# Kernel optimization log

Measured on AMD Instinct MI355X. Metric: run time of the kernel, lower is better.

Reference implementation:

```python
import math, functools
import jax, jax.numpy as jnp
from jax import lax
import numpy as np

D_MODEL = 2048
BATCH = 2
SEQ = 8192
DEPTH = 1
DEC_BATCH = 128
DEC_SEQ = 4
PAST_LEN = 16384

N_BRANCH = 3
BR_W = 1024
GDN_H = 8
GDN_DK = 128
GDN_DV = 128
GDN_QK = GDN_H * GDN_DK
GDN_W = GDN_H * GDN_DV
GDN_CONV_CH = 2 * GDN_QK + GDN_W
CONV_W = 4
GDN_CHUNK = 64
SWA_H = 16
SWA_KV = 2
SWA_G = SWA_H // SWA_KV
SWA_DH = 64
SWA_QW = SWA_H * SWA_DH
SWA_KVW = SWA_KV * SWA_DH
WINDOW = 128
N_BUCKETS = 32
MAX_DISTANCE = 128
N_MEM = 256
MEM_H = 4
MEM_DH = 256
MEM_W = MEM_H * MEM_DH
NORM_EPS = 1e-6
IN_SIZES = (GDN_QK, GDN_QK, GDN_W, GDN_W, GDN_H, GDN_H,
            SWA_QW, SWA_KVW, SWA_KVW, SWA_QW,
            MEM_W, MEM_W,
            N_BRANCH * D_MODEL)
IN_COLS = sum(IN_SIZES)


def rmsnorm(x, w):
    xf = x.astype(jnp.float32)
    y = xf * lax.rsqrt(jnp.mean(xf * xf, axis=-1, keepdims=True) + NORM_EPS)
    return (y * w.astype(jnp.float32)).astype(x.dtype)


def l2norm(x):
    return x * lax.rsqrt(jnp.sum(x * x, axis=-1, keepdims=True) + NORM_EPS)


def t5_bucket(dist):
    n = jnp.maximum(dist, 0)
    max_exact = N_BUCKETS // 2
    nf = jnp.maximum(n, 1).astype(jnp.float32)
    large = max_exact + (jnp.log(nf / max_exact) / math.log(MAX_DISTANCE / max_exact)
                         * (N_BUCKETS - max_exact)).astype(jnp.int32)
    large = jnp.minimum(large, N_BUCKETS - 1)
    return jnp.where(n < max_exact, n, large)


def rel_bias_logits(dist, table):
    bias = table.astype(jnp.float32)[t5_bucket(dist)]
    return jnp.moveaxis(bias, -1, 0).reshape(SWA_KV, SWA_G, dist.shape[0], dist.shape[1])


def sink_softmax(logits, sink):
    m = jnp.maximum(jnp.max(logits, axis=-1, keepdims=True), sink)
    p = jnp.exp(logits - m)
    return p / (jnp.sum(p, axis=-1, keepdims=True) + jnp.exp(sink - m))


def causal_conv(x, prefix, w):
    L = x.shape[1]
    xp = jnp.concatenate([prefix.astype(x.dtype), x], axis=1)
    y = sum(xp[:, j:j + L] * w[j] for j in range(CONV_W))
    return y, xp[:, xp.shape[1] - (CONV_W - 1):]


def gated_delta_chunked(q, k, v, g, beta, s0):
    B, L, H, dk = q.shape
    dv = v.shape[-1]
    C = math.gcd(L, GDN_CHUNK)
    N = L // C

    def blocks(t):
        return jnp.moveaxis(t.reshape(B, N, C, H, -1), 3, 1)

    q, k, v = blocks(q), blocks(k), blocks(v)
    g = blocks(g[..., None])[..., 0]
    beta = blocks(beta[..., None])[..., 0]
    gc = jnp.cumsum(g, axis=-1)
    idx = jnp.arange(C)
    causal = idx[:, None] >= idx[None, :]
    decay = jnp.exp(jnp.where(causal, gc[..., :, None] - gc[..., None, :], -jnp.inf))
    k_beta = k * beta[..., None]
    a_strict = jnp.where(idx[:, None] > idx[None, :],
                         jnp.einsum('bhncd,bhnsd->bhncs', k_beta, k) * decay, 0.0)
    rhs = jnp.concatenate([v * beta[..., None], k_beta * jnp.exp(gc)[..., None]], axis=-1)
    sol = lax.linalg.triangular_solve(a_strict + jnp.eye(C, dtype=a_strict.dtype), rhs,
                                      left_side=True, lower=True, unit_diagonal=True)
    u, w = sol[..., :dv], sol[..., dv:]
    att = jnp.einsum('bhncd,bhnsd->bhncs', q, k) * decay
    q_dec = q * jnp.exp(gc)[..., None]
    k_tail = k * jnp.exp(gc[..., -1:] - gc)[..., None]
    g_tot = jnp.exp(gc[..., -1])

    def step(S, inp):
        qd, kt, uu, ww, aa, gt = inp
        v_new = uu - jnp.einsum('bhcd,bhde->bhce', ww, S)
        o = jnp.einsum('bhcd,bhde->bhce', qd, S) + jnp.einsum('bhcs,bhse->bhce', aa, v_new)
        S = S * gt[..., None, None] + jnp.einsum('bhcd,bhce->bhde', kt, v_new)
        return S, o

    xs = tuple(jnp.moveaxis(t, 2, 0) for t in (q_dec, k_tail, u, w, att, g_tot))
    s_fin, o = lax.scan(step, s0, xs)
    o = jnp.moveaxis(jnp.moveaxis(o, 0, 2), 1, 3).reshape(B, L, H, dv)
    return o, s_fin


def gdn_branch(gq, gk, gv, gz, gb, ga, conv_prefix, s0, conv_w, a_log, dt_bias, norm_w):
    B, L, _ = gq.shape
    qkv = jnp.concatenate([gq, gk, gv], axis=-1)
    conv, conv_new = causal_conv(qkv, conv_prefix, conv_w)
    conv = jax.nn.silu(conv.astype(jnp.float32))
    q = conv[..., :GDN_QK].reshape(B, L, GDN_H, GDN_DK)
    k = conv[..., GDN_QK:2 * GDN_QK].reshape(B, L, GDN_H, GDN_DK)
    v = conv[..., 2 * GDN_QK:].reshape(B, L, GDN_H, GDN_DV)
    q = l2norm(q) * (GDN_DK ** -0.5)
    k = l2norm(k)
    beta = jax.nn.sigmoid(gb.astype(jnp.float32))
    g = -jnp.exp(a_log.astype(jnp.float32)) * jax.nn.softplus(
        ga.astype(jnp.float32) + dt_bias.astype(jnp.float32))
    o, s_new = gated_delta_chunked(q, k, v, g, beta, s0.astype(jnp.float32))
    o = o * lax.rsqrt(jnp.mean(o * o, axis=-1, keepdims=True) + NORM_EPS) * norm_w.astype(jnp.float32)
    o = o * jax.nn.silu(gz.astype(jnp.float32).reshape(B, L, GDN_H, GDN_DV))
    return o.reshape(B, L, GDN_W).astype(gq.dtype), s_new.astype(s0.dtype), conv_new


def swa_prompt(q, k, v, sinks, table):
    B, L, _, _ = q.shape
    nb = L // WINDOW
    qb = q.reshape(B, nb, WINDOW, SWA_KV, SWA_G, SWA_DH)

    def with_prev(t):
        tb = t.reshape(B, nb, WINDOW, SWA_KV, SWA_DH)
        prev = jnp.pad(tb, ((0, 0), (1, 0), (0, 0), (0, 0), (0, 0)))[:, :-1]
        return jnp.concatenate([prev, tb], axis=2)

    kk, vv = with_prev(k), with_prev(v)
    qi = jnp.arange(WINDOW)[:, None] + WINDOW
    sj = jnp.arange(2 * WINDOW)[None, :]
    dist = qi - sj
    valid = (dist >= 0) & (dist < WINDOW)
    mask = valid[None] & ((jnp.arange(nb)[:, None, None] > 0) | (sj[None] >= WINDOW))
    logits = jnp.einsum('bnqkgd,bnskd->bnkgqs', qb, kk, preferred_element_type=jnp.float32)
    logits = logits * (SWA_DH ** -0.5) + rel_bias_logits(dist, table)
    logits = jnp.where(mask[None, :, None, None], logits, -jnp.inf)
    probs = sink_softmax(logits, sinks.astype(jnp.float32).reshape(SWA_KV, SWA_G, 1, 1))
    o = jnp.einsum('bnkgqs,bnskd->bnqkgd', probs.astype(v.dtype), vv)
    return o.reshape(B, L, SWA_QW), k[:, L - WINDOW:], v[:, L - WINDOW:]


def swa_sample(q, k, v, sinks, table, cache_k, cache_v):
    Bd, S, _, _ = q.shape
    Wb = cache_k.shape[1]
    kk = jnp.concatenate([cache_k.astype(k.dtype), k], axis=1)
    vv = jnp.concatenate([cache_v.astype(v.dtype), v], axis=1)
    dist = (Wb + jnp.arange(S))[:, None] - jnp.arange(Wb + S)[None, :]
    valid = (dist >= 0) & (dist < WINDOW)
    qg = q.reshape(Bd, S, SWA_KV, SWA_G, SWA_DH)
    logits = jnp.einsum('bqkgd,bskd->bkgqs', qg, kk, preferred_element_type=jnp.float32)
    logits = logits * (SWA_DH ** -0.5) + rel_bias_logits(dist, table)
    logits = jnp.where(valid, logits, -jnp.inf)
    probs = sink_softmax(logits, sinks.astype(jnp.float32).reshape(SWA_KV, SWA_G, 1, 1))
    o = jnp.einsum('bkgqs,bskd->bqkgd', probs.astype(v.dtype), vv)
    return o.reshape(Bd, S, SWA_QW), kk[:, S:], vv[:, S:]


def mem_kv(mem, norm_w, w_kv):
    B, M, _ = mem.shape
    kv = jnp.einsum('bmd,de->bme', rmsnorm(mem, norm_w), w_kv)
    return (kv[..., :MEM_W].reshape(B, M, MEM_H, MEM_DH),
            kv[..., MEM_W:].reshape(B, M, MEM_H, MEM_DH))


def mem_attend(q, mk, mv):
    B, L, _ = q.shape
    qh = q.reshape(B, L, MEM_H, MEM_DH)
    logits = jnp.einsum('blhd,bmhd->bhlm', qh, mk.astype(q.dtype),
                        preferred_element_type=jnp.float32) * (MEM_DH ** -0.5)
    probs = jax.nn.softmax(logits, axis=-1)
    o = jnp.einsum('bhlm,bmhd->blhd', probs.astype(q.dtype), mv.astype(q.dtype))
    return o.reshape(B, L, MEM_W)


def trunk_layer(x, conv_prefix, s0, swa_fn, mem_k, mem_v, norm_in, w_in, conv_w, a_log,
                dt_bias, gdn_norm, sinks, rel_table, w_branch, w_out):
    B, L, _ = x.shape
    xn = rmsnorm(x, norm_in)
    proj = jnp.einsum('bld,de->ble', xn, w_in)
    cuts = np.cumsum(IN_SIZES)[:-1].tolist()
    (gq, gk, gv, gz, gb, ga, sq, sk, sv, sz, mq, mz, mg) = jnp.split(proj, cuts, axis=-1)
    o_gdn, s_new, conv_new = gdn_branch(gq, gk, gv, gz, gb, ga, conv_prefix, s0,
                                        conv_w, a_log, dt_bias, gdn_norm)
    o_swa, k_win, v_win = swa_fn(sq.reshape(B, L, SWA_H, SWA_DH),
                                 sk.reshape(B, L, SWA_KV, SWA_DH),
                                 sv.reshape(B, L, SWA_KV, SWA_DH), sinks, rel_table)
    o_swa = o_swa * jax.nn.silu(sz)
    o_mem = mem_attend(mq, mem_k, mem_v) * jax.nn.silu(mz)
    gates = jax.nn.sigmoid(mg.astype(jnp.float32)).astype(x.dtype).reshape(B, L, N_BRANCH, D_MODEL)
    merged = sum(gates[:, :, n] * jnp.einsum('blc,cd->bld', o_n, w_branch[n])
                 for n, o_n in enumerate((o_gdn, o_swa, o_mem)))
    y = x + jnp.einsum('bld,de->ble', merged, w_out)
    return y, s_new, conv_new, k_win, v_win


def setup_inputs(seed: int = 0) -> dict:
    key = jax.random.key(seed)
    ks = jax.random.split(key, 24)
    f32 = jnp.float32

    def nrm(k, shape, scale):
        return jax.random.normal(k, shape, f32) * scale

    swa_buf = min(WINDOW, PAST_LEN)
    a_init = jax.random.uniform(ks[12], (DEPTH, GDN_H), f32, 1.0, 16.0)
    dt = jnp.exp(jax.random.uniform(ks[13], (DEPTH, GDN_H), f32, math.log(1e-3), math.log(1e-1)))
    return {
        'x_prompt': nrm(ks[0], (BATCH, SEQ, D_MODEL), 1.0),
        'x_sample': nrm(ks[1], (DEC_BATCH, DEC_SEQ, D_MODEL), 1.0),
        'state_gdn': nrm(ks[2], (DEPTH, DEC_BATCH, GDN_H, GDN_DK, GDN_DV), 0.3),
        'state_gdn_conv': nrm(ks[3], (DEPTH, DEC_BATCH, CONV_W - 1, GDN_CONV_CH), 1.0),
        'cache_swa_k': nrm(ks[4], (DEPTH, DEC_BATCH, swa_buf, SWA_KV, SWA_DH), 1.0),
        'cache_swa_v': nrm(ks[5], (DEPTH, DEC_BATCH, swa_buf, SWA_KV, SWA_DH), 1.0),
        'cache_mem_k': nrm(ks[6], (DEPTH, DEC_BATCH, N_MEM, MEM_H, MEM_DH), 1.0),
        'cache_mem_v': nrm(ks[7], (DEPTH, DEC_BATCH, N_MEM, MEM_H, MEM_DH), 1.0),
        'mem_prompt': nrm(ks[8], (BATCH, N_MEM, D_MODEL), 1.0),
        'norm_in': 1.0 + nrm(ks[9], (DEPTH, D_MODEL), 0.02),
        'w_in': nrm(ks[10], (DEPTH, D_MODEL, IN_COLS), D_MODEL ** -0.5),
        'gdn_conv_w': nrm(ks[11], (DEPTH, CONV_W, GDN_CONV_CH), CONV_W ** -0.5),
        'gdn_a_log': jnp.log(a_init),
        'gdn_dt_bias': dt + jnp.log(-jnp.expm1(-dt)),
        'gdn_norm': 1.0 + nrm(ks[14], (DEPTH, GDN_DV), 0.02),
        'swa_sinks': nrm(ks[15], (DEPTH, SWA_H), 0.5),
        'rel_bias': nrm(ks[16], (N_BUCKETS, SWA_H), 0.5),
# ... rest of the reference not shown
```

## Files before the change

kernel.hip:

```cpp
#include <hip/hip_runtime.h>
#include <hip/hip_cooperative_groups.h>
#include <cstdio>
#include <cstdint>
namespace cg = cooperative_groups;

#ifndef MK_N_LAUNCHES
#define MK_N_LAUNCHES 1
#endif

#define LAS __attribute__((address_space(3)))
typedef unsigned short bf16_t;
typedef short bf16x8 __attribute__((ext_vector_type(8)));
typedef float f32x4 __attribute__((ext_vector_type(4)));
typedef unsigned u32x4 __attribute__((ext_vector_type(4)));
typedef unsigned u32x2 __attribute__((ext_vector_type(2)));

constexpr int D = 2048, SEQ = 8192, MP = 2 * SEQ, MS = 512, M = MP + MS;
constexpr int IN_COLS = 14608;
constexpr int NIN = 58 * 256;
constexpr float EPS = 1e-6f;
__host__ __device__ __forceinline__ int win_src_col(int j) {
    if (j < 4096) return j;
    if (j < 5120) return 4112 + (j - 4096);
    if (j < 6144) return 5392 + (j - 5120);
// ... 559 lines not shown
    bf16_t* UT = (bf16_t*)(F.ws + WS_UT); bf16_t* SN = (bf16_t*)(F.ws + WS_SN);
    const float* DEC = (const float*)(F.ws + WS_DEC); const float* GT = (const float*)(F.ws + WS_GT);
    LAS bf16_t* SS = (LAS bf16_t*)F.lds;
    LAS bf16_t* VS = SS + 16 * 136;
    LAS bf16_t* VU = VS + 16 * 72;
    f32x4 Sacc = {0.f, 0.f, 0.f, 0.f};
    for (int e = F.tid; e < 16 * 136 / 2; e += NTHREADS) ((LAS unsigned*)SS)[e] = 0u;
    struct Ops { bf16x8 wf[4], kf[2]; u32x2 u2; f32x4 dec4; float gt; };
#define SCAN_LOAD(o, n_) do { const size_t ci__ = (size_t)bh * 128 + ((n_) < 128 ? (n_) : 127); \
        _Pragma("unroll") for (int s = 0; s < 2; ++s) o.kf[s] = *(const bf16x8*)(KT + ci__ * 8192 + (16 * w + c) * 64 + 32 * s + 8 * q); \
        o.gt = GT[ci__]; \
        if (w < 4) { _Pragma("unroll") for (int s = 0; s < 4; ++s) o.wf[s] = *(const bf16x8*)(NEGW + ci__ * 8192 + (16 * w + c) * 128 + 32 * s + 8 * q); \
            o.u2 = *(const u32x2*)(UT + ci__ * 8192 + (dvs + c) * 64 + 16 * w + 4 * q); o.dec4 = *(const f32x4*)(DEC + ci__ * 64 + 16 * w + 4 * q); } } while (0)
#define SCAN_STEP(o, n_) do { const size_t ci = (size_t)bh * 128 + (n_); \
        if (w < 4) { \
            f32x4 v = {bf2f(o.u2.x & 0xffffu), bf2f(o.u2.x >> 16), bf2f(o.u2.y & 0xffffu), bf2f(o.u2.y >> 16)}; \
            _Pragma("unroll") for (int s = 0; s < 4; ++s) { const bf16x8 sf = *(const LAS bf16x8*)(SS + c * 136 + 32 * s + 8 * q); v = mfma16(o.wf[s], sf, v); } \
            *(LAS u32x2*)(VU + c * 72 + 16 * w + 4 * q) = pack4(v); \
            const f32x4 vd = v * o.dec4; \
            *(LAS u32x2*)(VS + c * 72 + 16 * w + 4 * q) = pack4(vd); \
        } else if (w == 4) {   \
            _Pragma("unroll") for (int u = 0; u < 4; ++u) { const int p = lane + 64 * u, r = p >> 4, cc = p & 15; \
                *(u32x4*)(SN + ci * 16384 + (dvs + r) * 128 + cc * 8) = *(const LAS u32x4*)(SS + r * 136 + cc * 8); } \
        } \
        asm volatile("s_waitcnt lgkmcnt(0)" ::: "memory"); __builtin_amdgcn_s_barrier(); asm volatile("" ::: "memory"); \
        Sacc = Sacc * o.gt; \
        _Pragma("unroll") for (int s = 0; s < 2; ++s) { const bf16x8 vf = *(const LAS bf16x8*)(VS + c * 72 + 32 * s + 8 * q); Sacc = mfma16(o.kf[s], vf, Sacc); } \
        if (w == 5) {   \
            _Pragma("unroll") for (int u = 0; u < 2; ++u) { const int p = lane + 64 * u, r = p >> 3, cc = p & 7; \
                *(u32x4*)(UT + ci * 8192 + (dvs + r) * 64 + cc * 8) = *(const LAS u32x4*)(VU + r * 72 + cc * 8); } } \
        { const u32x2 sp = pack4(Sacc); *(LAS u32x2*)(SS + c * 136 + 16 * w + 4 * q) = sp; } \
        asm volatile("s_waitcnt lgkmcnt(0)" ::: "memory"); __builtin_amdgcn_s_barrier(); asm volatile("" ::: "memory"); } while (0)
    Ops o0, o1, o2, o3;
    SCAN_LOAD(o0, 0); SCAN_LOAD(o1, 1); SCAN_LOAD(o2, 2);
    asm volatile("s_waitcnt lgkmcnt(0)" ::: "memory"); __builtin_amdgcn_s_barrier(); asm volatile("" ::: "memory");
#pragma unroll 1
    for (int n0 = 0; n0 < 128; n0 += 4) {
        SCAN_LOAD(o3, n0 + 3); SCAN_STEP(o0, n0);
        SCAN_LOAD(o0, n0 + 4); SCAN_STEP(o1, n0 + 1);
        SCAN_LOAD(o1, n0 + 5); SCAN_STEP(o2, n0 + 2);
        SCAN_LOAD(o2, n0 + 6); SCAN_STEP(o3, n0 + 3);
    }
#undef SCAN_LOAD
#undef SCAN_STEP
    float* so = F.out + O_GSP + (size_t)bh * 16384;
#pragma unroll
    for (int r = 0; r < 4; ++r) so[(size_t)(16 * w + 4 * q + r) * 128 + dvs + c] = Sacc[r];
}

__device__ __forceinline__ void gdn_out_item(Frame& F, int item) {
    const int b = item >> 7, n = item & 127, row0 = b * SEQ + 64 * n, lane = F.lane, h = F.wave, c = lane & 15, q = lane >> 4;
    const size_t ci = (size_t)(b * 8 + h) * 128 + n;
    const bf16_t* QN = (const bf16_t*)((const unsigned char*)F.out + DO_QN);
    const bf16_t* SN = (const bf16_t*)(F.ws + WS_SN) + ci * 16384; const bf16_t* VNT = (const bf16_t*)(F.ws + WS_UT) + ci * 8192; const bf16_t* ATT = (const bf16_t*)(F.ws + WS_ATT) + ci * 4096;
    const float* GC = (const float*)(F.ws + WS_GC); const bf16_t* GZ = (const bf16_t*)(F.ws + WS_GZ); bf16_t* OG = (bf16_t*)(F.ws + WS_OG); const float* gn = F.in[I_GNORM];
    LAS bf16_t* ol = (LAS bf16_t*)(F.lds + h * 18432);
    bf16x8 qf[4][4], af[4][2]; float egc[4], ss[4];
#pragma unroll
    for (int it = 0; it < 4; ++it) { const int i = 16 * it + c; const size_t r = (size_t)row0 + i;
#pragma unroll
        for (int s = 0; s < 4; ++s) qf[it][s] = *(const bf16x8*)(QN + r * 1024 + h * 128 + 32 * s + 8 * q);
#pragma unroll
        for (int s = 0; s < 2; ++s) af[it][s] = *(const bf16x8*)(ATT + i * 64 + 32 * s + 8 * q);
        egc[it] = GC[r * 8 + h]; ss[it] = 0.f; }
#pragma unroll 1
    for (int dt = 0; dt < 8; ++dt) {
        bf16x8 sf[4], vf[2];
#pragma unroll
        for (int s = 0; s < 4; ++s) sf[s] = *(const bf16x8*)(SN + (16 * dt + c) * 128 + 32 * s + 8 * q);
#pragma unroll
        for (int s = 0; s < 2; ++s) vf[s] = *(const bf16x8*)(VNT + (16 * dt + c) * 64 + 32 * s + 8 * q);
#pragma unroll
        for (int it = 0; it < 4; ++it) {
            f32x4 a = {0.f, 0.f, 0.f, 0.f};
#pragma unroll
            for (int s = 0; s < 4; ++s) a = mfma16(sf[s], qf[it][s], a);
            a = a * egc[it];
#pragma unroll
            for (int s = 0; s < 2; ++s) a = mfma16(vf[s], af[it][s], a);
            ss[it] += (a[0] * a[0] + a[1] * a[1]) + (a[2] * a[2] + a[3] * a[3]);
            *(LAS u32x2*)(ol + (16 * it + c) * 136 + 16 * dt + 4 * q) = pack4(a);
        }
    }
    LAS float* rsl = (LAS float*)(ol + 64 * 136);
#pragma unroll
    for (int it = 0; it < 4; ++it) { float s = ss[it]; s += __shfl_xor(s, 16); s += __shfl_xor(s, 32); if (q == 0) rsl[16 * it + c] = rsqrtf(s * (1.f / 128.f) + EPS); }
    LDS_WAIT();
#pragma unroll 4
    for (int u = 0; u < 16; ++u) { const int p = lane + 64 * u, tk = p >> 4, ch = p & 15;
        const size_t o = ((size_t)row0 + tk) * 1024 + h * 128 + ch * 8; const u32x4 z = *(const u32x4*)(GZ + o);
        const f32x4 g0 = *(const f32x4*)(gn + ch * 8), g1 = *(const f32x4*)(gn + ch * 8 + 4);
        const u32x4 pv = *(const LAS u32x4*)(ol + tk * 136 + ch * 8); const float r = rsl[tk]; u32x4 w;
        w.x = pk2(bf2f(pv.x & 0xffffu) * r * g0[0] * bf2f(z.x & 0xffffu), bf2f(pv.x >> 16) * r * g0[1] * bf2f(z.x >> 16));
        w.y = pk2(bf2f(pv.y & 0xffffu) * r * g0[2] * bf2f(z.y & 0xffffu), bf2f(pv.y >> 16) * r * g0[3] * bf2f(z.y >> 16));
        w.z = pk2(bf2f(pv.z & 0xffffu) * r * g1[0] * bf2f(z.z & 0xffffu), bf2f(pv.z >> 16) * r * g1[1] * bf2f(z.z >> 16));
        w.w = pk2(bf2f(pv.w & 0xffffu) * r * g1[2] * bf2f(z.w & 0xffffu), bf2f(pv.w >> 16) * r * g1[3] * bf2f(z.w >> 16));
        *(u32x4*)(OG + o) = w; }
    LDS_WAIT();
}

__device__ __forceinline__ void gdn_seq_item(Frame& F, int row0, int L, int h, const float* S0, float* Sout, bf16_t* OG) {
    const bf16_t* QN = (const bf16_t*)((unsigned char*)F.out + DO_QN); const bf16_t* KN = (const bf16_t*)((unsigned char*)F.out + DO_KN); const bf16_t* VNS = (const bf16_t*)((unsigned char*)F.out + DO_VNS);
    const float* Gp = (const float*)(F.ws + WS_G); const float* Bp = (const float*)(F.ws + WS_BETA);
    const int tid = F.tid, dvc = tid & 127, dkq = tid >> 7;
    constexpr int TB = 32;
    LAS float* sq = (LAS float*)F.lds;
    LAS float* sk = sq + TB * 128;
    LAS float* sv = sk + TB * 128;
    LAS float* sg = sv + TB * 128;
    LAS float* red = sg + 2 * TB;
    LAS float* redqk = red + 2 * 2 * 4 * 128;
    float S[32];
#pragma unroll
    for (int i = 0; i < 32; ++i) S[i] = S0 ? S0[(size_t)(32 * dkq + i) * 128 + dvc] : 0.f;
    int buf = 0;
    for (int t0 = 0; t0 < L; t0 += TB) {
        const int nb = (L - t0) < TB ? (L - t0) : TB;
        __syncthreads();
        for (int e = tid; e < nb * 128; e += NTHREADS) { const int tt = e >> 7, c = e & 127; const size_t o = (size_t)(row0 + t0 + tt) * 1024 + h * 128 + c;
            sq[e] = bf2f(QN[o]); sk[e] = bf2f(KN[o]); sv[e] = bf2f(VNS[o - (size_t)MP * 1024]); }
        if (tid < nb) { sg[tid] = expf(Gp[(size_t)(row0 + t0 + tid) * 8 + h]); sg[TB + tid] = Bp[(size_t)(row0 + t0 + tid) * 8 + h]; }
        __syncthreads();
        for (int tt = 0; tt < nb; ++tt) {
            const LAS float* kq = sk + tt * 128 + 32 * dkq; const LAS float* qq = sq + tt * 128 + 32 * dkq;
            float pk = 0.f, pq = 0.f, pqk = 0.f;
#pragma unroll
            for (int i = 0; i < 32; ++i) { const float kk = kq[i], qv = qq[i]; pk += kk * S[i]; pq += qv * S[i]; pqk += qv * kk; }
            LAS float* rb = red + buf * 1024;
            rb[dkq * 128 + dvc] = pk; rb[512 + dkq * 128 + dvc] = pq; if (dvc == 0) redqk[buf * 4 + dkq] = pqk;
            __syncthreads();
            const float kS = (rb[dvc] + rb[128 + dvc]) + (rb[256 + dvc] + rb[384 + dvc]);
            const float qS = (rb[512 + dvc] + rb[640 + dvc]) + (rb[768 + dvc] + rb[896 + dvc]);
            const float qk = (redqk[buf * 4] + redqk[buf * 4 + 1]) + (redqk[buf * 4 + 2] + redqk[buf * 4 + 3]);
            const float e = sg[tt], beta = sg[TB + tt];
            const float vnew = beta * (sv[tt * 128 + dvc] - e * kS);
            const float o = e * qS + qk * vnew;
#pragma unroll
            for (int i = 0; i < 32; ++i) S[i] = e * S[i] + kq[i] * vnew;
            if (dkq == 0) OG[(size_t)(row0 + t0 + tt) * 1024 + h * 128 + dvc] = (bf16_t)f2bf(o);
            buf ^= 1;
        }
    }
#pragma unroll
    for (int i = 0; i < 32; ++i) Sout[(size_t)(32 * dkq + i) * 128 + dvc] = S[i];
    __syncthreads();
}
__device__ __forceinline__ void p2_gdn_sample(Frame& F, int wk, int nwk, int lo, int hi) {
    bf16_t* OG = (bf16_t*)(F.ws + WS_OG);
    for (int q = lo + wk; q < hi; q += nwk) { const int bd = q >> 3, h = q & 7; gdn_seq_item(F, MP + bd * 4, 4, h, F.in[I_SGDN] + (size_t)q * 16384, F.out + O_GSS + (size_t)q * 16384, OG); }
}
__device__ __forceinline__ void p2_gdn_norm_sample(Frame& F) {
    const int gw = F.bid * NWAVES + F.wave, NGW = F.G * NWAVES, lane = F.lane;
    bf16_t* OG = (bf16_t*)(F.ws + WS_OG); const bf16_t* GZ = (const bf16_t*)(F.ws + WS_GZ); const float* gn = F.in[I_GNORM];
    for (int it = gw; it < MS * 8; it += NGW) {
        const size_t o = (size_t)(MP + (it >> 3)) * 1024 + (it & 7) * 128 + 2 * lane;
        const unsigned v = *(const unsigned*)(OG + o), z = *(const unsigned*)(GZ + o);
        const float a = bf2f(v & 0xffffu), b = bf2f(v >> 16);
        const float r = rsqrtf(wave_sum(a * a + b * b) * (1.f / 128.f) + EPS);
        *(unsigned*)(OG + o) = pk2(a * r * gn[2 * lane] * bf2f(z & 0xffffu), b * r * gn[2 * lane + 1] * bf2f(z >> 16));
    }
}

__device__ __forceinline__ void swa_wave_item(Frame& F, bool sample, int bidx, int t, int kv) {
    const int lane = F.lane;
    LAS float* qs = (LAS float*)(F.lds + F.wave * 8192);
    LAS float* ps = qs + 512;
    const bf16_t* SQ = (const bf16_t*)(F.ws + WS_SQ); const bf16_t* SKV = (const bf16_t*)(F.ws + WS_SKV); const bf16_t* SZ = (const bf16_t*)(F.ws + WS_SZ);
    const float* BT = (const float*)(F.ws + WS_BTAB);
    const int row = sample ? MP + bidx * 4 + t : bidx * SEQ + t;
    const int qpos = sample ? 128 + t : t;
    for (int e = lane; e < 512; e += 64) qs[e] = bf2f(SQ[(size_t)row * 1024 + kv * 512 + e]);
    LDS_WAIT();
#pragma unroll 1
    for (int u = 0; u < 2; ++u) {
        const int j = lane + 64 * u; const int kp = qpos - j;
        float kr[64];
        const bool valid = kp >= 0;
        if (valid) {
            if (sample && kp < 128) { const float* p = F.in[I_CSK] + (((size_t)bidx * 128 + kp) * 2 + kv) * 64;
#pragma unroll
// ... 74 lines not shown
    sum += __shfl_xor(sum, 16); sum += __shfl_xor(sum, 32);
    const float inv = 1.f / sum;
    bf16x8 pf[8];
#pragma unroll
    for (int ks = 0; ks < 8; ++ks) pf[ks] = cat8(pack4(sacc[2 * ks]), pack4(sacc[2 * ks + 1]));
#pragma unroll 4
    for (int dt = 0; dt < 16; ++dt) { f32x4 o = {0.f, 0.f, 0.f, 0.f};
#pragma unroll
        for (int ks = 0; ks < 8; ++ks) { const bf16_t* vp = VTp + (size_t)(16 * dt + c) * 256 + 32 * ks + 4 * q;
            o = mfma16(cat8(*(const u32x2*)vp, *(const u32x2*)(vp + 16)), pf[ks], o); }
        const size_t oo = qrow * 1024 + h * 256 + 16 * dt + 4 * q; const u32x2 z = *(const u32x2*)(MZ + oo);
        o[0] *= inv * bf2f(z.x & 0xffffu); o[1] *= inv * bf2f(z.x >> 16); o[2] *= inv * bf2f(z.y & 0xffffu); o[3] *= inv * bf2f(z.y >> 16);
        *(u32x2*)(OM + oo) = pack4(o); }
}
__device__ __forceinline__ void swa_mfma_item(Frame& F, int b, int h, int a) {
    const int lane = F.lane, c = lane & 15, q = lane >> 4, kv = h >> 3;
    const bf16_t* SQ = (const bf16_t*)(F.ws + WS_SQ); const bf16_t* SKV = (const bf16_t*)(F.ws + WS_SKV); const bf16_t* SZ = (const bf16_t*)(F.ws + WS_SZ); bf16_t* OS = (bf16_t*)(F.ws + WS_OS);
    const bf16_t* VTp = (const bf16_t*)(F.ws + WS_VTS) + (size_t)((b * 2 + kv) * 64) * SEQ;
    const LAS float* BTl = (const LAS float*)(F.lds + LDS_BT) + h * 128;
    const size_t qrow = (size_t)b * SEQ + 16 * a + c;
    bf16x8 qf[2];
#pragma unroll
    for (int s = 0; s < 2; ++s) qf[s] = *(const bf16x8*)(SQ + qrow * 1024 + h * 64 + 32 * s + 8 * q);
    f32x4 p[10];
    const float sink = F.in[I_SINKS][h];
    float mx = sink;
#pragma unroll
    for (int u = 0; u < 9; ++u) {
        const int kbase = 16 * (a - 8 + u);
        f32x4 d = {0.f, 0.f, 0.f, 0.f};
        if (kbase >= 0) {
#pragma unroll
            for (int s = 0; s < 2; ++s) d = mfma16(*(const bf16x8*)(SKV + ((size_t)b * SEQ + kbase + c) * 256 + kv * 64 + 32 * s + 8 * q), qf[s], d);
        }
#pragma unroll
        for (int r = 0; r < 4; ++r) { const int dist = (16 * a + c) - (kbase + 4 * q + r); const bool valid = kbase >= 0 && dist >= 0 && dist < 128;
            const float l = valid ? d[r] * 0.125f + BTl[dist & 127] : -INFINITY; d[r] = l; mx = fmaxf(mx, l); }
        p[u] = d;
    }
    mx = fmaxf(mx, __shfl_xor(mx, 16)); mx = fmaxf(mx, __shfl_xor(mx, 32));
    float sum = 0.f;
#pragma unroll
    for (int u = 0; u < 9; ++u)
#pragma unroll
        for (int r = 0; r < 4; ++r) { const float e = __expf(p[u][r] - mx); p[u][r] = e; sum += e; }
    p[9] = (f32x4){0.f, 0.f, 0.f, 0.f};
    sum += __shfl_xor(sum, 16); sum += __shfl_xor(sum, 32);
    const float inv = 1.f / (sum + __expf(sink - mx));
    bf16x8 pf[5];
#pragma unroll
    for (int ks = 0; ks < 5; ++ks) pf[ks] = cat8(pack4(p[2 * ks]), pack4(p[2 * ks + 1]));
#pragma unroll
    for (int dt = 0; dt < 4; ++dt) { f32x4 o = {0.f, 0.f, 0.f, 0.f};
#pragma unroll
        for (int ks = 0; ks < 5; ++ks) { int m0 = 16 * (a - 8 + 2 * ks) + 4 * q, m1 = m0 + 16;
            m0 = m0 < 0 ? 0 : m0; m1 = m1 < 0 ? 0 : (m1 > SEQ - 4 ? SEQ - 4 : m1);
            const bf16_t* vp = VTp + (size_t)(16 * dt + c) * SEQ;
            o = mfma16(cat8(*(const u32x2*)(vp + m0), *(const u32x2*)(vp + m1)), pf[ks], o); }
        const size_t oo = qrow * 1024 + h * 64 + 16 * dt + 4 * q; const u32x2 z = *(const u32x2*)(SZ + oo);
        o[0] *= inv * bf2f(z.x & 0xffffu); o[1] *= inv * bf2f(z.x >> 16); o[2] *= inv * bf2f(z.y & 0xffffu); o[3] *= inv * bf2f(z.y >> 16);
        *(u32x2*)(OS + oo) = pack4(o); }
}
__device__ __forceinline__ void swa_wg_item(Frame& F, int b, int kv, int qb) {
    int lane_ = F.lane, tid_ = F.tid; asm volatile("" : "+v"(lane_), "+v"(tid_));
    const int lane = lane_, c = lane & 15, q = lane >> 4, tid = tid_, h = kv * 8 + F.wave;
    const bf16_t* SQ = (const bf16_t*)(F.ws + WS_SQ); const bf16_t* SKV = (const bf16_t*)(F.ws + WS_SKV); const bf16_t* SZ = (const bf16_t*)(F.ws + WS_SZ); bf16_t* OS = (bf16_t*)(F.ws + WS_OS);
    const bf16_t* VTg = (const bf16_t*)(F.ws + WS_VTS) + (size_t)((b * 2 + kv) * 64) * SEQ;
    LAS unsigned char* Kl = F.lds; LAS unsigned char* Vl = F.lds + 32768;
    const LAS float* BTl = (const LAS float*)(F.lds + LDS_BT) + h * 128;
    const int kstart = 128 * (qb - 1);
    __syncthreads();
    {   u32x4 kr[4], vr[4];
#pragma unroll
        for (int u = 0; u < 4; ++u) { const int p = tid + 512 * u, key = p >> 3, ch = p & 7;
            kr[u] = (kstart + key >= 0) ? *(const u32x4*)(SKV + ((size_t)b * SEQ + kstart + key) * 256 + kv * 64 + ch * 8) : (u32x4){0u, 0u, 0u, 0u};
            const int d = p >> 5, c16 = p & 31;
            vr[u] = (kstart + c16 * 8 >= 0) ? *(const u32x4*)(VTg + (size_t)d * SEQ + kstart + c16 * 8) : (u32x4){0u, 0u, 0u, 0u}; }
#pragma unroll
        for (int u = 0; u < 4; ++u) { const int p = tid + 512 * u, key = p >> 3, ch = p & 7;
            *(LAS u32x4*)(Kl + key * 128 + ((ch ^ ((key >> 1) & 7)) << 4)) = kr[u];
            const int d = p >> 5, c16 = p & 31;
            *(LAS u32x4*)(Vl + d * 512 + (((2 * c16) ^ (2 * (d & 15))) << 3)) = vr[u]; } }
    __syncthreads();
    const float sink = F.in[I_SINKS][h];
    bf16x8 qfa[8][2];
#pragma unroll
    for (int ap = 0; ap < 8; ++ap)
#pragma unroll
        for (int s = 0; s < 2; ++s) qfa[ap][s] = *(const bf16x8*)(SQ + ((size_t)b * SEQ + 128 * qb + 16 * ap + c) * 1024 + h * 64 + 32 * s + 8 * q);
#pragma unroll
    for (int ap = 0; ap < 8; ++ap) {
        const size_t qrow = (size_t)b * SEQ + 128 * qb + 16 * ap + c;
        bf16x8 qf[2]; qf[0] = qfa[ap][0]; qf[1] = qfa[ap][1];
        u32x2 zz[4];
#pragma unroll
        for (int dt = 0; dt < 4; ++dt) zz[dt] = *(const u32x2*)(SZ + qrow * 1024 + h * 64 + 16 * dt + 4 * q);
        f32x4 p[10]; float mx = sink;
#pragma unroll
        for (int u = 0; u < 9; ++u) {
            const int wt = ap + u, row = 16 * wt + c;
            f32x4 d = {0.f, 0.f, 0.f, 0.f};
#pragma unroll
            for (int s = 0; s < 2; ++s) d = mfma16(*(const LAS bf16x8*)(Kl + row * 128 + (((4 * s + q) ^ ((row >> 1) & 7)) << 4)), qf[s], d);
            const bool tile_ok = (qb > 0) || (wt >= 8);
#pragma unroll
            for (int r = 0; r < 4; ++r) { const int dist = 128 - 16 * u + c - 4 * q - r; const bool valid = tile_ok && dist >= 0 && dist < 128;
                const float l = valid ? d[r] * 0.125f + BTl[dist & 127] : -INFINITY; d[r] = l; mx = fmaxf(mx, l); }
            p[u] = d;
        }
        mx = fmaxf(mx, __shfl_xor(mx, 16)); mx = fmaxf(mx, __shfl_xor(mx, 32));
        float sum = 0.f;
#pragma unroll
        for (int u = 0; u < 9; ++u)
#pragma unroll
            for (int r = 0; r < 4; ++r) { const float e = __expf(p[u][r] - mx); p[u][r] = e; sum += e; }
        p[9] = (f32x4){0.f, 0.f, 0.f, 0.f};
        sum += __shfl_xor(sum, 16); sum += __shfl_xor(sum, 32);
        const float inv = 1.f / (sum + __expf(sink - mx));
        bf16x8 pf[5];
#pragma unroll
        for (int ks = 0; ks < 5; ++ks) pf[ks] = cat8(pack4(p[2 * ks]), pack4(p[2 * ks + 1]));
#pragma unroll
        for (int dt = 0; dt < 4; ++dt) { f32x4 o = {0.f, 0.f, 0.f, 0.f}; const int dd = 16 * dt + c; const LAS unsigned char* vrow = Vl + dd * 512; const int sw = 2 * (dd & 15);
#pragma unroll
            for (int ks = 0; ks < 5; ++ks) { const int wt0 = ap + 2 * ks; int wt1 = wt0 + 1; wt1 = wt1 > 15 ? 15 : wt1;
                const u32x2 v0 = *(const LAS u32x2*)(vrow + (((4 * wt0 + q) ^ sw) << 3)), v1 = *(const LAS u32x2*)(vrow + (((4 * wt1 + q) ^ sw) << 3));
                o = mfma16(cat8(v0, v1), pf[ks], o); }
            const size_t oo = qrow * 1024 + h * 64 + 16 * dt + 4 * q; const u32x2 z = zz[dt];
            o[0] *= inv * bf2f(z.x & 0xffffu); o[1] *= inv * bf2f(z.x >> 16); o[2] *= inv * bf2f(z.y & 0xffffu); o[3] *= inv * bf2f(z.y >> 16);
            *(u32x2*)(OS + oo) = pack4(o); }
        asm volatile("" ::: "memory");
    }
}
__device__ __forceinline__ void mem_wg_item(Frame& F, int b, int h, int qblk) {
    int lane_ = F.lane, tid_ = F.tid; asm volatile("" : "+v"(lane_), "+v"(tid_));
    const int lane = lane_, c = lane & 15, q = lane >> 4, tid = tid_, w = F.wave;
    const bf16_t* Kg = (const bf16_t*)(F.ws + WS_MEMKV) + (size_t)(b * 256) * 2048 + h * 256;
    const bf16_t* VTg = (const bf16_t*)(F.ws + WS_MVT) + (size_t)((b * 4 + h) * 256) * 256;
    const bf16_t* MQ = (const bf16_t*)(F.ws + WS_MQ); const bf16_t* MZ = (const bf16_t*)(F.ws + WS_MZ); bf16_t* OM = (bf16_t*)(F.ws + WS_OM);
    LAS unsigned char* L = F.lds;
    __syncthreads();
#pragma unroll
    for (int hf = 0; hf < 2; ++hf) { u32x4 kr[8];
#pragma unroll
        for (int u = 0; u < 8; ++u) { const int p = tid + 512 * (u + 8 * hf), key = p >> 5, ch = p & 31; kr[u] = *(const u32x4*)(Kg + (size_t)key * 2048 + ch * 8); }
#pragma unroll
        for (int u = 0; u < 8; ++u) { const int p = tid + 512 * (u + 8 * hf), key = p >> 5, ch = p & 31; *(LAS u32x4*)(L + key * 512 + ((ch ^ (key & 15)) << 4)) = kr[u]; } }
    __syncthreads();
    size_t qrow[2];
#pragma unroll
    for (int t = 0; t < 2; ++t) qrow[t] = (size_t)b * SEQ + 256 * qblk + 32 * w + 16 * t + c;
    f32x4 sacc[2][16];
#pragma unroll
    for (int mt = 0; mt < 16; ++mt) { sacc[0][mt] = (f32x4){0.f, 0.f, 0.f, 0.f}; sacc[1][mt] = (f32x4){0.f, 0.f, 0.f, 0.f}; }
    bf16x8 qn0 = *(const bf16x8*)(MQ + qrow[0] * 1024 + h * 256 + 8 * q), qn1 = *(const bf16x8*)(MQ + qrow[1] * 1024 + h * 256 + 8 * q);
#pragma unroll 1
    for (int s = 0; s < 8; ++s) {
        const bf16x8 q0 = qn0, q1 = qn1; const int sn = s < 7 ? s + 1 : 7;
        qn0 = *(const bf16x8*)(MQ + qrow[0] * 1024 + h * 256 + 32 * sn + 8 * q); qn1 = *(const bf16x8*)(MQ + qrow[1] * 1024 + h * 256 + 32 * sn + 8 * q);
#pragma unroll
        for (int mt = 0; mt < 16; ++mt) { const int row = 16 * mt + c;
            const bf16x8 kf = *(const LAS bf16x8*)(L + row * 512 + (((4 * s + q) ^ (row & 15)) << 4));
            sacc[0][mt] = mfma16(kf, q0, sacc[0][mt]); sacc[1][mt] = mfma16(kf, q1, sacc[1][mt]); }
        asm volatile("" ::: "memory");
    }
    float inv[2]; bf16x8 pf[2][8];
    const float sc = 0.0625f * 1.4426950408889634f;
#pragma unroll
    for (int t = 0; t < 2; ++t) { float mx = -INFINITY;
#pragma unroll
        for (int mt = 0; mt < 16; ++mt) mx = fmaxf(mx, fmaxf(fmaxf(sacc[t][mt][0], sacc[t][mt][1]), fmaxf(sacc[t][mt][2], sacc[t][mt][3])));
        mx = fmaxf(mx, __shfl_xor(mx, 16)); mx = fmaxf(mx, __shfl_xor(mx, 32));
        float sum = 0.f;
#pragma unroll
        for (int mt = 0; mt < 16; ++mt)
#pragma unroll
            for (int r = 0; r < 4; ++r) { const float e = exp2f((sacc[t][mt][r] - mx) * sc); sacc[t][mt][r] = e; sum += e; }
        sum += __shfl_xor(sum, 16); sum += __shfl_xor(sum, 32); inv[t] = 1.f / sum;
#pragma unroll
        for (int ks = 0; ks < 8; ++ks) pf[t][ks] = cat8(pack4(sacc[t][2 * ks]), pack4(sacc[t][2 * ks + 1])); }
    __syncthreads();
#pragma unroll
    for (int hf = 0; hf < 2; ++hf) { u32x4 vr[8];
#pragma unroll
        for (int u = 0; u < 8; ++u) { const int p = tid + 512 * (u + 8 * hf), d = p >> 5, c16 = p & 31; vr[u] = *(const u32x4*)(VTg + (size_t)d * 256 + c16 * 8); }
#pragma unroll
        for (int u = 0; u < 8; ++u) { const int p = tid + 512 * (u + 8 * hf), d = p >> 5, c16 = p & 31; *(LAS u32x4*)(L + d * 512 + (((2 * c16) ^ (2 * (d & 15))) << 3)) = vr[u]; } }
    __syncthreads();
    u32x2 zn0 = *(const u32x2*)(MZ + qrow[0] * 1024 + h * 256 + 4 * q), zn1 = *(const u32x2*)(MZ + qrow[1] * 1024 + h * 256 + 4 * q);
#pragma unroll 1
    for (int dt = 0; dt < 16; ++dt) { f32x4 o0 = {0.f, 0.f, 0.f, 0.f}, o1 = {0.f, 0.f, 0.f, 0.f}; const int dd = 16 * dt + c;
        const u32x2 zc0 = zn0, zc1 = zn1; const int dn = dt < 15 ? dt + 1 : 15;
        zn0 = *(const u32x2*)(MZ + qrow[0] * 1024 + h * 256 + 16 * dn + 4 * q); zn1 = *(const u32x2*)(MZ + qrow[1] * 1024 + h * 256 + 16 * dn + 4 * q); const LAS unsigned char* vrow = L + dd * 512; const int sw = 2 * (dd & 15);
#pragma unroll
        for (int ks = 0; ks < 8; ++ks) { const bf16x8 vf = cat8(*(const LAS u32x2*)(vrow + (((8 * ks + q) ^ sw) << 3)), *(const LAS u32x2*)(vrow + (((8 * ks + 4 + q) ^ sw) << 3)));
            o0 = mfma16(vf, pf[0][ks], o0); o1 = mfma16(vf, pf[1][ks], o1); }
#pragma unroll
        for (int t = 0; t < 2; ++t) { f32x4 o = t ? o1 : o0; const size_t oo = qrow[t] * 1024 + h * 256 + 16 * dt + 4 * q; const u32x2 z = t ? zc1 : zc0;
            o[0] *= inv[t] * bf2f(z.x & 0xffffu); o[1] *= inv[t] * bf2f(z.x >> 16); o[2] *= inv[t] * bf2f(z.y & 0xffffu); o[3] *= inv[t] * bf2f(z.y >> 16);
            *(u32x2*)(OM + oo) = pack4(o); }
        asm volatile("" ::: "memory"); }
// ... 136 lines not shown
    unsigned char* ws; float* out; const float* xp; const float* xs;
    __device__ __forceinline__ void operator()(const f32x4 (&acc)[2][2][4][2], const pg8::Unit& u, int wr, int wc, int fr, int fq) const {
        const int row0 = u.pm * 256 + wr * 64 + fr, col0 = u.pn * 256 + wc * 32 + 8 * fq;
        if (u.job != 0) {
#pragma unroll
            for (int ai = 0; ai < 2; ++ai)
#pragma unroll
                for (int m = 0; m < 4; ++m) { const int r = row0 + ai * 128 + m * 16; float* yp = (float*)(ws + WS_YP) + ((size_t)(u.job - 1) * MS + (r - MP)) * D;
#pragma unroll
                    for (int bj = 0; bj < 2; ++bj) { const int c = col0 + bj * 128; *(f32x4*)(yp + c) = acc[ai][bj][m][0]; *(f32x4*)(yp + c + 4) = acc[ai][bj][m][1]; } }
            return;
        }
#pragma unroll
        for (int ai = 0; ai < 2; ++ai)
#pragma unroll
            for (int mh = 0; mh < 2; ++mh) {
                f32x4 xv[2][2][2];
#pragma unroll
                for (int mm = 0; mm < 2; ++mm)
#pragma unroll
                    for (int bj = 0; bj < 2; ++bj) { const float* xr = xp + (size_t)(row0 + ai * 128 + (2 * mh + mm) * 16) * D + col0 + bj * 128; xv[mm][bj][0] = *(const f32x4*)xr; xv[mm][bj][1] = *(const f32x4*)(xr + 4); }
#pragma unroll
                for (int mm = 0; mm < 2; ++mm)
#pragma unroll
                    for (int bj = 0; bj < 2; ++bj) { float* yr = out + (size_t)(row0 + ai * 128 + (2 * mh + mm) * 16) * D + col0 + bj * 128;
                        *(f32x4*)yr = acc[ai][bj][2 * mh + mm][0] + xv[mm][bj][0]; *(f32x4*)(yr + 4) = acc[ai][bj][2 * mh + mm][1] + xv[mm][bj][1]; }
            }
    }
};
__device__ __forceinline__ void p3_combine_sample(Frame& F) {
    const u32x4* ps = (const u32x4*)(F.ws + WS_PS); u32x4* mg = (u32x4*)(F.ws + WS_MERGED + (size_t)MP * 2048 * 2);
    constexpr int NV = MS * 2048 / 8;
    for (int i = F.bid * NTHREADS + F.tid; i < NV; i += F.G * NTHREADS) { const u32x4 a = ps[i], b = ps[NV + i], c = ps[2 * NV + i]; u32x4 o;
        o.x = pk2(bf2f(a.x & 0xffffu) + bf2f(b.x & 0xffffu) + bf2f(c.x & 0xffffu), bf2f(a.x >> 16) + bf2f(b.x >> 16) + bf2f(c.x >> 16));
        o.y = pk2(bf2f(a.y & 0xffffu) + bf2f(b.y & 0xffffu) + bf2f(c.y & 0xffffu), bf2f(a.y >> 16) + bf2f(b.y >> 16) + bf2f(c.y >> 16));
        o.z = pk2(bf2f(a.z & 0xffffu) + bf2f(b.z & 0xffffu) + bf2f(c.z & 0xffffu), bf2f(a.z >> 16) + bf2f(b.z >> 16) + bf2f(c.z >> 16));
        o.w = pk2(bf2f(a.w & 0xffffu) + bf2f(b.w & 0xffffu) + bf2f(c.w & 0xffffu), bf2f(a.w >> 16) + bf2f(b.w >> 16) + bf2f(c.w >> 16));
        mg[i] = o; }
}
__device__ __forceinline__ void p5_final_norm(Frame& F) {
    const int gw = F.bid * NWAVES + F.wave, NGW = F.G * NWAVES, lane = F.lane;
    const f32x4* wn = (const f32x4*)F.in[I_NORMF] + lane;
    for (int r = gw; r < M; r += NGW) {
        f32x4* y = (f32x4*)(F.out + (size_t)r * D) + lane;
        f32x4 v[8]; float s = 0.f;
        if (r >= MP) { const f32x4* xs4 = (const f32x4*)(F.in[I_XS] + (size_t)(r - MP) * D) + lane; const f32x4* yp4 = (const f32x4*)((const float*)(F.ws + WS_YP) + (size_t)(r - MP) * D) + lane;
#pragma unroll
            for (int j = 0; j < 8; ++j) { f32x4 a = xs4[64 * j];
#pragma unroll
                for (int kq = 0; kq < 4; ++kq) a = a + yp4[(size_t)kq * MS * D / 4 + 64 * j];
                v[j] = a; s += (a.x * a.x + a.y * a.y) + (a.z * a.z + a.w * a.w); } }
        else
#pragma unroll
        for (int j = 0; j < 8; ++j) { v[j] = y[64 * j]; s += (v[j].x * v[j].x + v[j].y * v[j].y) + (v[j].z * v[j].z + v[j].w * v[j].w); }
        const float sc = rsqrtf(wave_sum(s) * (1.f / D) + EPS);
#pragma unroll
        for (int j = 0; j < 8; ++j) { const f32x4 w = wn[64 * j]; f32x4 o = v[j]; o.x *= sc * w.x; o.y *= sc * w.y; o.z *= sc * w.z; o.w *= sc * w.w; y[64 * j] = o; }
    }
}

constexpr int N_PHASES = 10;
__global__ void __launch_bounds__(NTHREADS, 2) hybrid_fwd(Args args) {
    extern __shared__ __attribute__((aligned(16))) unsigned char lds_raw[];
    cg::grid_group grid = cg::this_grid();
    Frame F;
    F.lds = (LAS unsigned char*)lds_raw; F.tid = threadIdx.x; F.lane = F.tid & 63; F.wave = __builtin_amdgcn_readfirstlane(F.tid >> 6);
    F.G = gridDim.x; F.bid = blockIdx.x; F.in = args.in; F.out = args.out; F.ws = args.ws;
    const int lo = args.ph_lo, hi = args.ph_hi;
    if (lo < 0) grid.sync();
    if (F.tid < 64) ((LAS unsigned*)(F.lds + LDS_CTL))[F.tid] = 0u;
    __syncthreads();
    const XcdBarrier bar = xcd_barrier_post((unsigned*)(F.ws + WS_CTL), (volatile LAS unsigned*)(F.lds + LDS_CTL));
#define IN(k) (lo <= (k) && (k) < hi)
#define SEAM(k) do { if (IN(k) && IN((k) + 1)) xcd_barrier(bar); } while (0)
    if (IN(0)) p0_prologue(F);
    SEAM(0);
    if (IN(1)) { SchedP1 S{F.G, F.bid, F.ws, (const unsigned char*)F.out + DO_XN}; EpiP1 E{F.ws, F.out}; pg8::gemm_phase<EpiP1, SchedP1>(F.lds, D, S, E); }
    SEAM(1);
    if (IN(2)) { p2_conv(F); __syncthreads(); for (int it = F.bid; it < 256; it += F.G) mem_sample_item(F, it >> 1, it & 1); }
    SEAM(2);
    if (IN(3)) p2_prep(F);
    SEAM(3);
    if (IN(4)) {
        constexpr int GSPLIT = 640;
        if (F.bid < 128) { scan_item(F, F.bid & 15, F.bid >> 4); __syncthreads(); p2_gdn_sample(F, F.bid, 128, 0, GSPLIT); }
        else { const int wk = F.bid - 128, nwk = F.G - 128; p2_attn_prompt(F, wk, nwk); __syncthreads(); p2_swa_sample(F, wk, nwk); __syncthreads(); p2_gdn_sample(F, wk, nwk, GSPLIT, 1024); }
    }
    SEAM(4);
    if (IN(5)) { for (int it = F.bid; it < 256; it += F.G) gdn_out_item(F, it); p2_gdn_norm_sample(F); }
    SEAM(5);
    if (IN(6)) { SchedP3 S{F.G, F.bid, F.ws}; EpiP3 E{F.ws}; pg8::gemm_phase<EpiP3, SchedP3>(F.lds, 1024, S, E); }
    SEAM(6);
    if (IN(7)) p3_combine_sample(F);
    SEAM(7);
    if (IN(8)) { SchedP4 S{F.G, F.bid, F.ws}; EpiP4 E{F.ws, F.out, F.in[I_XP], F.in[I_XS]}; pg8::gemm_phase<EpiP4, SchedP4>(F.lds, D, S, E); }
    SEAM(8);
    if (IN(9)) p5_final_norm(F);
#undef IN
#undef SEAM
}

extern "C" void kernel_launch(void* const* d_in, const int* in_sizes, int n_in, void* d_out, int out_size, void* d_ws, size_t ws_size, hipStream_t stream) {
    static int grid = 0;
    if (grid == 0) {
        if (n_in != 22 || out_size != (int)O_END || ws_size < WS_END) { fprintf(stderr, "kernel_launch: unexpected shapes (n_in %d out %d ws %zu need %zu)\n", n_in, out_size, ws_size, (size_t)WS_END); grid = -1; return; }
        int dev = 0, cus = 0, per_cu = 0;
        hipGetDevice(&dev); hipDeviceGetAttribute(&cus, hipDeviceAttributeMultiprocessorCount, dev);
        hipFuncSetAttribute((const void*)hybrid_fwd, hipFuncAttributeMaxDynamicSharedMemorySize, LDS_BYTES);
        hipOccupancyMaxActiveBlocksPerMultiprocessor(&per_cu, (const void*)hybrid_fwd, NTHREADS, LDS_BYTES);
        if (per_cu < 1) { fprintf(stderr, "kernel_launch: occupancy query says %d blocks per CU\n", per_cu); grid = -1; return; }
        grid = cus;
    }
    if (grid < 0) return;
    Args a{};
    for (int i = 0; i < 22; ++i) a.in[i] = (const float*)d_in[i];
    a.out = (float*)d_out; a.ws = (unsigned char*)d_ws;
    if (hipMemsetAsync((char*)d_ws + WS_CTL, 0, XCD_BAR_WORDS * 4, stream) != hipSuccess) { fprintf(stderr, "kernel_launch: hipMemsetAsync failed\n"); return; }
#if MK_N_LAUNCHES == 1
    a.ph_lo = 0; a.ph_hi = N_PHASES;
    void* kargs[] = {&a};
    hipError_t e = hipLaunchCooperativeKernel((const void*)hybrid_fwd, dim3(grid), dim3(NTHREADS), kargs, LDS_BYTES, stream);
    if (e != hipSuccess) fprintf(stderr, "cooperative launch failed: %s (grid %d)\n", hipGetErrorString(e), grid);
#endif
}
```

Baseline: 2.014 ms.

## Hoist SWA bias and mask, use exp2 softmax, register-based gated norm, rebalance GDN split

The sliding-window prompt attention now precomputes per-lane relative-position bias and window masks once per workgroup, with everything pre-scaled by log2(e) so the softmax can use exp2f. The gated RMSNorm epilogue in the GDN output item keeps the per-row rsqrt values in registers, using the MFMA lane layout directly instead of round-tripping through LDS with a remapped loop. The split of sample GDN work between the scan blocks and the attention blocks moves from 640 to 512. Together these aim to trim ALU work and LDS traffic in phase 4/5 and to rebalance load, at the cost of extra registers for the 36-entry bias array and narrower 8-byte global accesses in the epilogue.

```diff
diff --git a/kernel.hip b/kernel.hip
--- a/kernel.hip
+++ b/kernel.hip
@@ -665,20 +665,18 @@
             *(LAS u32x2*)(ol + (16 * it + c) * 136 + 16 * dt + 4 * q) = pack4(a);
         }
     }
-    LAS float* rsl = (LAS float*)(ol + 64 * 136);
-#pragma unroll
-    for (int it = 0; it < 4; ++it) { float s = ss[it]; s += __shfl_xor(s, 16); s += __shfl_xor(s, 32); if (q == 0) rsl[16 * it + c] = rsqrtf(s * (1.f / 128.f) + EPS); }
+    float rs[4];
+#pragma unroll
+    for (int it = 0; it < 4; ++it) { float s = ss[it]; s += __shfl_xor(s, 16); s += __shfl_xor(s, 32); rs[it] = rsqrtf(s * (1.f / 128.f) + EPS); }
     LDS_WAIT();
-#pragma unroll 4
-    for (int u = 0; u < 16; ++u) { const int p = lane + 64 * u, tk = p >> 4, ch = p & 15;
-        const size_t o = ((size_t)row0 + tk) * 1024 + h * 128 + ch * 8; const u32x4 z = *(const u32x4*)(GZ + o);
-        const f32x4 g0 = *(const f32x4*)(gn + ch * 8), g1 = *(const f32x4*)(gn + ch * 8 + 4);
-        const u32x4 pv = *(const LAS u32x4*)(ol + tk * 136 + ch * 8); const float r = rsl[tk]; u32x4 w;
-        w.x = pk2(bf2f(pv.x & 0xffffu) * r * g0[0] * bf2f(z.x & 0xffffu), bf2f(pv.x >> 16) * r * g0[1] * bf2f(z.x >> 16));
-        w.y = pk2(bf2f(pv.y & 0xffffu) * r * g0[2] * bf2f(z.y & 0xffffu), bf2f(pv.y >> 16) * r * g0[3] * bf2f(z.y >> 16));
-        w.z = pk2(bf2f(pv.z & 0xffffu) * r * g1[0] * bf2f(z.z & 0xffffu), bf2f(pv.z >> 16) * r * g1[1] * bf2f(z.z >> 16));
-        w.w = pk2(bf2f(pv.w & 0xffffu) * r * g1[2] * bf2f(z.w & 0xffffu), bf2f(pv.w >> 16) * r * g1[3] * bf2f(z.w >> 16));
-        *(u32x4*)(OG + o) = w; }
+#pragma unroll
+    for (int it = 0; it < 4; ++it)
+#pragma unroll
+        for (int dt = 0; dt < 8; ++dt) { const size_t o = ((size_t)row0 + 16 * it + c) * 1024 + h * 128 + 16 * dt + 4 * q; const u32x2 z = *(const u32x2*)(GZ + o); const f32x4 g4 = *(const f32x4*)(gn + 16 * dt + 4 * q);
+            const u32x2 pv = *(const LAS u32x2*)(ol + (16 * it + c) * 136 + 16 * dt + 4 * q); f32x4 v;
+            v[0] = bf2f(pv.x & 0xffffu) * rs[it] * g4[0] * bf2f(z.x & 0xffffu); v[1] = bf2f(pv.x >> 16) * rs[it] * g4[1] * bf2f(z.x >> 16);
+            v[2] = bf2f(pv.y & 0xffffu) * rs[it] * g4[2] * bf2f(z.y & 0xffffu); v[3] = bf2f(pv.y >> 16) * rs[it] * g4[3] * bf2f(z.y >> 16);
+            *(u32x2*)(OG + o) = pack4(v); }
     LDS_WAIT();
 }
 
@@ -919,7 +917,13 @@
             const int d = p >> 5, c16 = p & 31;
             *(LAS u32x4*)(Vl + d * 512 + (((2 * c16) ^ (2 * (d & 15))) << 3)) = vr[u]; } }
     __syncthreads();
-    const float sink = F.in[I_SINKS][h];
+    const float L2E = 1.4426950408889634f;
+    const float sink = F.in[I_SINKS][h] * L2E;
+    float bias[9][4];
+#pragma unroll
+    for (int u = 0; u < 9; ++u)
+#pragma unroll
+        for (int r = 0; r < 4; ++r) { const int dist = 128 - 16 * u + c - 4 * q - r; bias[u][r] = (dist >= 0 && dist < 128) ? BTl[dist & 127] * L2E : -INFINITY; }
     bf16x8 qfa[8][2];
 #pragma unroll
     for (int ap = 0; ap < 8; ++ap)
@@ -939,10 +943,9 @@
             f32x4 d = {0.f, 0.f, 0.f, 0.f};
 #pragma unroll
             for (int s = 0; s < 2; ++s) d = mfma16(*(const LAS bf16x8*)(Kl + row * 128 + (((4 * s + q) ^ ((row >> 1) & 7)) << 4)), qf[s], d);
-            const bool tile_ok = (qb > 0) || (wt >= 8);
-#pragma unroll
-            for (int r = 0; r < 4; ++r) { const int dist = 128 - 16 * u + c - 4 * q - r; const bool valid = tile_ok && dist >= 0 && dist < 128;
-                const float l = valid ? d[r] * 0.125f + BTl[dist & 127] : -INFINITY; d[r] = l; mx = fmaxf(mx, l); }
+            const float tmask = ((qb > 0) || (wt >= 8)) ? 0.f : -INFINITY;
+#pragma unroll
+            for (int r = 0; r < 4; ++r) { const float l = d[r] * (0.125f * L2E) + (bias[u][r] + tmask); d[r] = l; mx = fmaxf(mx, l); }
             p[u] = d;
         }
         mx = fmaxf(mx, __shfl_xor(mx, 16)); mx = fmaxf(mx, __shfl_xor(mx, 32));
@@ -950,10 +953,10 @@
 #pragma unroll
         for (int u = 0; u < 9; ++u)
 #pragma unroll
-            for (int r = 0; r < 4; ++r) { const float e = __expf(p[u][r] - mx); p[u][r] = e; sum += e; }
+            for (int r = 0; r < 4; ++r) { const float e = exp2f(p[u][r] - mx); p[u][r] = e; sum += e; }
         p[9] = (f32x4){0.f, 0.f, 0.f, 0.f};
         sum += __shfl_xor(sum, 16); sum += __shfl_xor(sum, 32);
-        const float inv = 1.f / (sum + __expf(sink - mx));
+        const float inv = 1.f / (sum + exp2f(sink - mx));
         bf16x8 pf[5];
 #pragma unroll
         for (int ks = 0; ks < 5; ++ks) pf[ks] = cat8(pack4(p[2 * ks]), pack4(p[2 * ks + 1]));
@@ -1256,7 +1259,7 @@
     if (IN(3)) p2_prep(F);
     SEAM(3);
     if (IN(4)) {
-        constexpr int GSPLIT = 640;
+        constexpr int GSPLIT = 512;
         if (F.bid < 128) { scan_item(F, F.bid & 15, F.bid >> 4); __syncthreads(); p2_gdn_sample(F, F.bid, 128, 0, GSPLIT); }
         else { const int wk = F.bid - 128, nwk = F.G - 128; p2_attn_prompt(F, wk, nwk); __syncthreads(); p2_swa_sample(F, wk, nwk); __syncthreads(); p2_gdn_sample(F, wk, nwk, GSPLIT, 1024); }
     }
```

Result: no change. 1.994 ms (-1.0%).
